# Kernel tuning notes

Measured on AMD Instinct MI355X. Metric: run time of the kernel, lower is better.

Reference implementation:

```python
import math
import jax, jax.numpy as jnp
from jax import lax
import numpy as np

D_MODEL = 1024
BATCH = 8
SEQ = 4096
DEPTH = 2
DEC_BATCH = 8
DEC_SEQ = 64

CHUNK = 64
N_META = 16
EPS = 1e-6
F32 = jnp.float32

SSD_HEADS = 8
SSD_HEAD_DIM = 64
SSD_INNER = SSD_HEADS * SSD_HEAD_DIM
SSD_GROUPS = 2
SSD_STATE = 128
SSD_CONV = 4
SSD_CONV_DIM = SSD_INNER + 2 * SSD_GROUPS * SSD_STATE
SSD_IN = SSD_INNER + SSD_CONV_DIM + SSD_HEADS

RW_HEADS = 8
RW_HEAD_DIM = 64
RW_DIM = RW_HEADS * RW_HEAD_DIM
RW_DECAY_LORA = 64
RW_A_LORA = 64
RW_GATE_LORA = 128
RW_IN = 3 * RW_DIM + RW_DECAY_LORA + RW_A_LORA + RW_GATE_LORA
RW_GN_EPS = 64e-5

HG_HEADS = 4
HG_KEY = 128
HG_VAL = 128
HG_KDIM = HG_HEADS * HG_KEY
HG_VDIM = HG_HEADS * HG_VAL
HG_IN = 2 * HG_KDIM + 2 * HG_VDIM

D_MIX = SSD_INNER + RW_DIM + HG_VDIM
N_IN = SSD_IN + RW_IN + HG_IN
D_FF = -(-8 * D_MODEL // (3 * 256)) * 256
EXP_CLAMP = 60.0


def _split(a, sizes):
    return jnp.split(a, np.cumsum(sizes)[:-1].tolist(), axis=-1)


def _rmsnorm(x, w):
    xf = x.astype(F32)
    y = xf * lax.rsqrt(jnp.mean(jnp.square(xf), -1, keepdims=True) + EPS)
    return (y * w.astype(F32)).astype(x.dtype)


def _group_rmsnorm(x, w, n_groups):
    shp = x.shape
    xf = x.astype(F32).reshape(shp[:-1] + (n_groups, shp[-1] // n_groups))
    y = xf * lax.rsqrt(jnp.mean(jnp.square(xf), -1, keepdims=True) + EPS)
    return y.reshape(shp) * w.astype(F32)


def _group_layernorm(x, w, b, n_groups, eps):
    shp = x.shape
    xf = x.astype(F32).reshape(shp[:-1] + (n_groups, shp[-1] // n_groups))
    mu = jnp.mean(xf, -1, keepdims=True)
    var = jnp.mean(jnp.square(xf - mu), -1, keepdims=True)
    y = (xf - mu) * lax.rsqrt(var + eps)
    return y.reshape(shp) * w.astype(F32) + b.astype(F32)


def _masked_exp(diff, mask):
    return jnp.where(mask, jnp.exp(jnp.where(mask, diff, 0.0)), 0.0)


def _causal_conv(u, buf, w, b):
    up = jnp.concatenate([buf.astype(u.dtype), u], axis=1)
    T = u.shape[1]
    y = sum(up[:, j:j + T] * w[j] for j in range(SSD_CONV)) + b
    return jax.nn.silu(y), up[:, -(SSD_CONV - 1):]


def _token_shift(u, prev, mu):
    shifted = jnp.concatenate([prev[:, None].astype(u.dtype), u[:, :-1]], axis=1)
    return u + (shifted - u) * mu, u[:, -1]


def _ssd_chunk_scan(x, loga, Bm, Cm, h0, chunk):
    b, T = x.shape[:2]
    n = T // chunk
    R = SSD_HEADS // SSD_GROUPS
    mask = jnp.tril(jnp.ones((chunk, chunk), bool))[None, :, :, None, None]

    def blocks(a):
        return jnp.moveaxis(a.astype(F32).reshape((b, n, chunk) + a.shape[2:]), 1, 0)

    def step(h, inp):
        xc, ac, bc, cc = inp
        xg = xc.reshape(b, chunk, SSD_GROUPS, R, SSD_HEAD_DIM)
        cum = jnp.cumsum(ac, axis=1).reshape(b, chunk, SSD_GROUPS, R)
        L = _masked_exp(cum[:, :, None] - cum[:, None], mask)
        cb = jnp.einsum('bign,bjgn->bijg', cc, bc)
        y = jnp.einsum('bijgr,bjgrp->bigrp', L * cb[..., None], xg)
        y = y + jnp.einsum('bign,bgrpn->bigrp', cc, h) * jnp.exp(cum)[..., None]
        h = h * jnp.exp(cum[:, -1])[..., None, None] + jnp.einsum(
            'bjgrp,bjgn->bgrpn', xg * jnp.exp(cum[:, -1:] - cum)[..., None], bc)
        return h, y

    hg0 = h0.astype(F32).reshape(b, SSD_GROUPS, R, SSD_HEAD_DIM, SSD_STATE)
    hT, ys = lax.scan(step, hg0, (blocks(x), blocks(loga), blocks(Bm), blocks(Cm)))
    y = jnp.moveaxis(ys, 0, 1).reshape(b, T, SSD_HEADS, SSD_HEAD_DIM)
    return y, hT.reshape(b, SSD_HEADS, SSD_HEAD_DIM, SSD_STATE)


def _gla_chunk_scan(q, k, v, logf, S0, chunk):
    b, T, H, K = q.shape
    n = T // chunk
    mask = jnp.tril(jnp.ones((chunk, chunk), bool))[None, :, :, None, None]

    def blocks(a):
        return jnp.moveaxis(a.astype(F32).reshape((b, n, chunk) + a.shape[2:]), 1, 0)

    def step(S, inp):
        qc, kc, vc, fc = inp
        cum = jnp.cumsum(fc, axis=1)
        dec = _masked_exp(cum[:, :, None] - cum[:, None], mask)
        A = jnp.einsum('bijhk,bjhk->bijh', dec * qc[:, :, None], kc)
        o = jnp.einsum('bijh,bjhv->bihv', A, vc) + jnp.einsum('bihk,bhkv->bihv', qc * jnp.exp(cum), S)
        S = S * jnp.exp(cum[:, -1])[..., None] + jnp.einsum(
            'bjhk,bjhv->bhkv', kc * jnp.exp(cum[:, -1:] - cum), vc)
        return S, o

    ST, os_ = lax.scan(step, S0.astype(F32), tuple(blocks(a) for a in (q, k, v, logf)))
    return jnp.moveaxis(os_, 0, 1).reshape(b, T, H, v.shape[-1]), ST


def _rwkv7_scan(r, w, k, v, a, bb, S0):
    def step(S, inp):
        rt, wt, kt, vt, at, bt = inp
        sa = jnp.einsum('bhvk,bhk->bhv', S, at)
        S = S * wt[:, :, None, :] + sa[..., None] * bt[:, :, None, :] + vt[..., None] * kt[:, :, None, :]
        return S, jnp.einsum('bhvk,bhk->bhv', S, rt)

    xs = tuple(jnp.moveaxis(t.astype(F32), 1, 0) for t in (r, w, k, v, a, bb))
    ST, outs = lax.scan(step, S0.astype(F32), xs)
    return jnp.moveaxis(outs, 0, 1), ST


def _run_segments(scan_fn, arrays, state, segs):
    outs, start = [], 0
    for length, chunk in segs:
        y, state = scan_fn(*[a[:, start:start + length] for a in arrays], state, chunk)
        outs.append(y)
        start += length
    return jnp.concatenate(outs, axis=1), state


def _lower_bounds(logits):
    s = jax.nn.softmax(logits.astype(F32), axis=0)
    return jnp.cumsum(s, axis=0) - s[0]


def _mixer(h, l, ssm0, conv0, rw0, shift0, hg0, segs, p):
    b, T, _ = h.shape
    proj = jnp.einsum('btd,dn->btn', h, p['w_in'][l])
    z, xbc, dt_raw, rw_in, hg_in = _split(proj, [SSD_INNER, SSD_CONV_DIM, SSD_HEADS, RW_IN, HG_IN])

    xbc, conv_new = _causal_conv(xbc, conv0, p['conv_w'][l], p['conv_b'][l])
    xs, Bm, Cm = _split(xbc.astype(F32), [SSD_INNER, SSD_GROUPS * SSD_STATE, SSD_GROUPS * SSD_STATE])
    dt = jax.nn.softplus(dt_raw.astype(F32) + p['dt_bias'][l])
    loga = -jnp.exp(p['a_log'][l].astype(F32)) * dt
    xh = xs.reshape(b, T, SSD_HEADS, SSD_HEAD_DIM)
    y_ssd, ssm_new = _run_segments(
        _ssd_chunk_scan,
        (xh * dt[..., None], loga, Bm.reshape(b, T, SSD_GROUPS, SSD_STATE), Cm.reshape(b, T, SSD_GROUPS, SSD_STATE)),
        ssm0, segs)
    y_ssd = (y_ssd + p['d_skip'][l][:, None] * xh).reshape(b, T, SSD_INNER)
    y_ssd = _group_rmsnorm(y_ssd * jax.nn.silu(z.astype(F32)), p['ssd_norm_w'][l], SSD_GROUPS)

    rw_in, shift_new = _token_shift(rw_in, shift0, p['rw_mu'][l])
    r, k, v, xw, xa, xg = _split(rw_in.astype(F32), [RW_DIM] * 3 + [RW_DECAY_LORA, RW_A_LORA, RW_GATE_LORA])
    logw = -jax.nn.softplus(-(p['rw_w0'][l] + jnp.tanh(xw) @ p['rw_w2'][l])) - 0.5
    decay = jnp.exp(-jnp.exp(logw))
    a = jax.nn.sigmoid(p['rw_a0'][l] + xa @ p['rw_a2'][l])
    g = jax.nn.sigmoid(xg) @ p['rw_g2'][l]
    heads = lambda t: t.reshape(b, T, RW_HEADS, RW_HEAD_DIM)
    kk = heads(k * p['rw_kk'][l])
    kk = kk * lax.rsqrt(jnp.sum(kk * kk, -1, keepdims=True) + 1e-12)
    k = k * (1.0 + (a - 1.0) * p['rw_ka'][l])
    rh, kh, vh, ah = heads(r), heads(k), heads(v), heads(a)
    o_rw, rw_new = _rwkv7_scan(rh, heads(decay), kh, vh, -kk, kk * ah, rw0)
    o_rw = _group_layernorm(o_rw.reshape(b, T, RW_DIM), p['rw_lnx_w'][l], p['rw_lnx_b'][l], RW_HEADS, RW_GN_EPS)
    bonus = jnp.sum(rh * kh * p['rw_rk'][l].reshape(RW_HEADS, RW_HEAD_DIM), -1, keepdims=True) * vh
    y_rw = (o_rw + bonus.reshape(b, T, RW_DIM)) * g

    q, fz, inp, gg = _split(hg_in.astype(F32), [HG_KDIM, HG_KDIM, HG_VDIM, HG_VDIM])
    lb = _lower_bounds(p['hg_lb_logits'])[l]
    logf = jax.nn.log_sigmoid(fz) + jnp.log1p(lb * jnp.exp(jnp.minimum(-fz, EXP_CLAMP)))
    kg = (1.0 - lb) * jax.nn.sigmoid(-fz)
    hk = lambda t: t.reshape(b, T, HG_HEADS, HG_KEY)
    o_hg, hg_new = _run_segments(
        _gla_chunk_scan, (hk(q), hk(kg), inp.reshape(b, T, HG_HEADS, HG_VAL), hk(logf)), hg0, segs)
    y_hg = _group_rmsnorm(o_hg.reshape(b, T, HG_VDIM), p['hg_norm_w'][l], HG_HEADS) * jax.nn.silu(gg)

    y = jnp.concatenate([y_ssd, y_rw, y_hg], axis=-1).astype(h.dtype)
    out = jnp.einsum('btm,md->btd', y, p['w_out'][l])
    dt_ = h.dtype
    return out, (ssm_new.astype(dt_), conv_new.astype(dt_), rw_new.astype(dt_),
                 shift_new.astype(dt_), hg_new.astype(dt_))


def _swiglu(h, wg, wu, wd):
    return (jax.nn.silu(h @ wg) * (h @ wu)) @ wd


def _trunk(x, states, segs, p):
    new = [[] for _ in range(5)]
    for l in range(DEPTH):
        st = [s[l] for s in states]
        m, ns = _mixer(_rmsnorm(x, p['norm1_w'][l]), l, *st, segs, p)
        x = x + m
        x = x + _swiglu(_rmsnorm(x, p['norm2_w'][l]), p['w_gate'][l], p['w_up'][l], p['w_down'][l])
        for lst, s in zip(new, ns):
            lst.append(s)
    return _rmsnorm(x, p['final_norm_w']), [jnp.stack(lst) for lst in new]


def setup_inputs(seed: int = 0) -> dict:
    k = jax.random.split(jax.random.key(seed), 40)

    def nrm(i, shape, scale):
        return jax.random.normal(k[i], shape, jnp.float32) * scale

    L = DEPTH
    dt0 = jnp.exp(jax.random.uniform(k[12], (L, SSD_HEADS), jnp.float32, math.log(1e-3), math.log(1e-1)))
    return {
        'x_prompt': nrm(0, (BATCH, SEQ, D_MODEL), 1.0),
        'x_sample': nrm(1, (DEC_BATCH, DEC_SEQ, D_MODEL), 1.0),
        'state_ssm': nrm(2, (L, DEC_BATCH, SSD_HEADS, SSD_HEAD_DIM, SSD_STATE), 0.1),
        'state_conv': nrm(3, (L, DEC_BATCH, SSD_CONV - 1, SSD_CONV_DIM), 1.0),
        'state_rwkv': nrm(4, (L, DEC_BATCH, RW_HEADS, RW_HEAD_DIM, RW_HEAD_DIM), 0.1),
        'state_shift': nrm(5, (L, DEC_BATCH, RW_IN), 1.0),
# ... rest of the reference not shown
```

## Files before the change

kernel.hip:

```cpp
#include <hip/hip_runtime.h>
#include <hip/hip_bf16.h>
#include <hip/hip_cooperative_groups.h>
#include <cstdio>
namespace cg = cooperative_groups;

#ifndef MEGA
#define MEGA 1
#endif

typedef unsigned short u16;
using bf16x8 = __attribute__((ext_vector_type(8))) short;
using f32x16 = __attribute__((ext_vector_type(16))) float;
using f32x4v = __attribute__((ext_vector_type(4))) float;

constexpr int DM = 1024;
constexpr int M_TOT = 33408;
constexpr int M_PROMPT = 32896;
constexpr int T_P = 4112;
constexpr int LDP = 5376;
constexpr int N_IN = 5384;
constexpr int D_FF = 2816;
constexpr int NBLK16 = M_TOT / 16;
constexpr int C_Z = 0, C_R = 512, C_GG = 1024, C_XBC = 1536, C_K = 2560, C_V = 3072, C_XW = 3584, C_XA = 3648,
              C_XG = 3712, C_Q = 3840, C_F = 4352, C_I = 4864;
constexpr long O_YP = 0, O_YS = 33554432, O_PSSM = 34078720, O_PCONV = 35127296, O_PRWKV = 35176448,
               O_PSHIFT = 35700736, O_PHGRN = 35729408, O_SSSM = 36777984, O_SCONV = 37826560,
               O_SRWKV = 37875712, O_SSHIFT = 38400000, O_SHGRN = 38428672;

constexpr long OFF_W1T = 0, OFF_WOT = 5505024, OFF_WGU = 7077888, OFF_WDT = 12845056, OFF_W2T = 15728640, OFF_A2T = 15761408, OFF_G2T = 15794176, WB_TOTAL = 15859712;
constexpr long FOFF_RS = 0, FOFF_DTRAW = 33408, FOFF_RKS = 300672, FB_TOTAL = 567936;
struct Params {
  const float *x_prompt, *x_sample, *state_ssm, *state_conv, *state_rwkv, *state_shift, *state_hgrn, *meta,
      *norm1_w, *w_in, *conv_w, *conv_b, *dt_bias, *a_log, *d_skip, *ssd_norm_w, *rw_mu, *rw_w0, *rw_w2, *rw_a0,
      *rw_a2, *rw_g2, *rw_kk, *rw_ka, *rw_rk, *rw_lnx_w, *rw_lnx_b, *hg_lb, *hg_norm_w, *w_out, *norm2_w, *w_gate,
      *w_up, *w_down, *final_w;
  float* out;
  u16 *XB, *PROJ, *WB, *BND, *BND2, *ORW, *RWX;
  float *FB;
  unsigned* bar;
};

__device__ __forceinline__ u16 f2bf(float f) {
  unsigned u = __float_as_uint(f);
  u += 0x7fffu + ((u >> 16) & 1u);
  return (u16)(u >> 16);
}
__device__ __forceinline__ float bf2f(u16 h) { return __uint_as_float(((unsigned)h) << 16); }
__device__ __forceinline__ float frcp_(float x) { return __builtin_amdgcn_rcpf(x); }
__device__ __forceinline__ float sigmoidf_(float x) { return frcp_(1.f + __expf(-x)); }
__device__ __forceinline__ float siluf_(float x) { return x * frcp_(1.f + __expf(-x)); }
__device__ __forceinline__ float softplusf_(float x) { return x > 20.f ? x : log1pf(__expf(x)); }

template <int CTRL>
__device__ __forceinline__ float dppf(float v) {
  return __int_as_float(__builtin_amdgcn_update_dpp(0, __float_as_int(v), CTRL, 0xF, 0xF, true));
}
__device__ __forceinline__ float sum16(float v) {
  v += dppf<0xB1>(v);
  v += dppf<0x4E>(v);
  v += dppf<0x141>(v);
  v += dppf<0x140>(v);
  return v;
}
__device__ __forceinline__ void sum16x2(float& a, float& b) {
  a += dppf<0xB1>(a); b += dppf<0xB1>(b);
  a += dppf<0x4E>(a); b += dppf<0x4E>(b);
  a += dppf<0x141>(a); b += dppf<0x141>(b);
  a += dppf<0x140>(a); b += dppf<0x140>(b);
}
__device__ __forceinline__ float sum64(float v) {
  v = sum16(v);
  v += __shfl_xor(v, 16);
  v += __shfl_xor(v, 32);
  return v;
}

#define NOPK(x) asm("" : "+v"(x))
__device__ __forceinline__ int opaque_tid() {
  int t = threadIdx.x;
  asm volatile("" : "+v"(t));
  return t;
}
__device__ __forceinline__ int opaque_s(int v) {
  asm volatile("" : "+s"(v));
  return v;
}
#define BID opaque_s((int)blockIdx.x)
#define NBLK opaque_s((int)gridDim.x)
__device__ __forceinline__ int seq_base(int s) { return s < 8 ? s * T_P : M_PROMPT + (s - 8) * 64; }
__device__ __forceinline__ int seq_len(int s) { return s < 8 ? T_P : 64; }

__device__ __forceinline__ void phase_embed(const Params& p) {
  const long n4 = (long)M_TOT * 256;
  for (long idx = (long)BID * 256 + threadIdx.x, st_ = (long)NBLK * 256; idx < n4; idx += st_) {
    int m = (int)(idx >> 8), c4 = ((int)idx & 255) * 4;
    const float* src;
    if (m < M_PROMPT) {
      int b = m / T_P, t = m - b * T_P;
      src = (t < 16) ? p.meta + (long)t * DM : p.x_prompt + ((long)b * 4096 + (t - 16)) * DM;
    } else {
      src = p.x_sample + (long)(m - M_PROMPT) * DM;
    }
    float4 v = *(const float4*)(src + c4);
    ushort4 o;
    o.x = f2bf(v.x); o.y = f2bf(v.y); o.z = f2bf(v.z); o.w = f2bf(v.w);
    *(ushort4*)(p.XB + (long)m * DM + c4) = o;
  }
}

template <bool HAS_SCALE>
__device__ __forceinline__ void conv_tile(const float* __restrict__ src, int ldsrc, int srccol0, const float* __restrict__ scale,
                          u16* __restrict__ dst, int K, int k0, int n0, float* tile  ) {
  const int tid = opaque_tid();
  __syncthreads();
  {
    int nn = tid & 63, kb = tid >> 6;
#pragma unroll
    for (int i = 0; i < 16; ++i) {
      int kk = kb + 4 * i;
      float v = src[(long)(k0 + kk) * ldsrc + srccol0 + nn];
      if (HAS_SCALE) v *= scale[k0 + kk];
      tile[kk * 65 + nn] = v;
    }
  }
  __syncthreads();
  {
    int nn = tid >> 2, kq = (tid & 3) * 16;
    u16* d = dst + (long)(n0 + nn) * K + k0 + kq;
#pragma unroll
    for (int j = 0; j < 16; j += 2) {
      unsigned w = f2bf(tile[(kq + j) * 65 + nn]) | ((unsigned)f2bf(tile[(kq + j + 1) * 65 + nn]) << 16);
      *(unsigned*)(d + j) = w;
    }
  }
}

__device__ __forceinline__ int w1_srccol(int n0) {
  if (n0 < 512) return n0;
  if (n0 < 1024) return n0 - 512 + 1544;
  if (n0 < 1536) return n0 - 1024 + 4872;
  if (n0 < 2560) return n0 - 1536 + 512;
  if (n0 < 3840) return n0 - 2560 + 2056;
  return n0 - 3840 + 3336;
}

constexpr int CV_W1 = 16 * 84, CV_WO = 24 * 16, CV_WGU = 16 * 88, CV_WD = 44 * 16;
constexpr int CV_LORA = 32;
constexpr int CV_TOTAL = CV_W1 + CV_WO + CV_WGU + CV_WD + CV_LORA;

__device__ __forceinline__ void phase_convert(const Params& p, int l, float* smem) {
  for (int u = BID, nb_ = NBLK; u < CV_TOTAL; u += nb_) {
    if (u < CV_W1) {
      int kt = u % 16, nt = u / 16;
      conv_tile<true>(p.w_in + (long)l * DM * N_IN, N_IN, w1_srccol(nt * 64), p.norm1_w + l * DM, (p.WB + OFF_W1T), 1024, kt * 64,
                nt * 64, smem);
    } else if (u < CV_W1 + CV_WO) {
      int v = u - CV_W1;
      int kt = v % 24, nt = v / 24;
      conv_tile<false>(p.w_out + (long)l * 1536 * DM, DM, nt * 64, nullptr, (p.WB + OFF_WOT), 1536, kt * 64, nt * 64, smem);
    } else if (u < CV_W1 + CV_WO + CV_WGU) {
      int v = u - CV_W1 - CV_WO;
      int kt = v % 16, nt = v / 16;
      const float* wg = p.w_gate + (long)l * DM * D_FF;
      const float* wu = p.w_up + (long)l * DM * D_FF;
      const float* sc = p.norm2_w + l * DM;
      const int tid = opaque_tid();
      __syncthreads();
      {
        int nn = tid & 63, kb = tid >> 6;
        const float* src = (nn < 32) ? wg : wu;
        int col = nt * 32 + (nn & 31);
#pragma unroll
        for (int i = 0; i < 16; ++i) {
          int kk = kb + 4 * i;
          smem[kk * 65 + nn] = src[(long)(kt * 64 + kk) * D_FF + col] * sc[kt * 64 + kk];
        }
      }
      __syncthreads();
      {
        int nn = tid >> 2, kq = (tid & 3) * 16;
        u16* d = (p.WB + OFF_WGU) + (long)(nt * 64 + nn) * 1024 + kt * 64 + kq;
#pragma unroll
        for (int j = 0; j < 16; j += 2) {
          unsigned w = f2bf(smem[(kq + j) * 65 + nn]) | ((unsigned)f2bf(smem[(kq + j + 1) * 65 + nn]) << 16);
          *(unsigned*)(d + j) = w;
        }
      }
    } else if (u >= CV_W1 + CV_WO + CV_WGU + CV_WD) {
      int v = u - (CV_W1 + CV_WO + CV_WGU + CV_WD);
      const int tid = opaque_tid();
#pragma unroll 4
      for (int i = 0; i < 16; ++i) {
        int e = v * 4096 + i * 256 + tid;
        if (e < 32768) {
          int n = e >> 6, k = e & 63;
          (p.WB + OFF_W2T)[e] = f2bf(p.rw_w2[(long)l * 64 * 512 + k * 512 + n]);
        } else if (e < 65536) {
          int e2 = e - 32768, n = e2 >> 6, k = e2 & 63;
          (p.WB + OFF_A2T)[e2] = f2bf(p.rw_a2[(long)l * 64 * 512 + k * 512 + n]);
        } else {
          int e2 = e - 65536, n = e2 >> 7, k = e2 & 127;
          (p.WB + OFF_G2T)[e2] = f2bf(p.rw_g2[(long)l * 128 * 512 + k * 512 + n]);
        }
      }
    } else {
      int v = u - CV_W1 - CV_WO - CV_WGU;
      int kt = v % 44, nt = v / 44;
      conv_tile<false>(p.w_down + (long)l * D_FF * DM, DM, nt * 64, nullptr, (p.WB + OFF_WDT), D_FF, kt * 64, nt * 64, smem);
    }
  }
}

template <bool WITH_DT>
__device__ __forceinline__ void phase_rowstat(const Params& p, int l, float* smem) {
  const int tid = opaque_tid(), lane = tid & 63, wid = tid >> 6;
  float* dtw = smem;
  if (WITH_DT) {
    __syncthreads();
    const float* w = p.w_in + (long)l * DM * N_IN + 1536;
    const float* nw = p.norm1_w + l * DM;
    for (int i = tid; i < 8192; i += 256) {
// ... 615 lines not shown
  const float dtb = p.dt_bias[l * 8 + h];
  const float aexp = __expf(p.a_log[l * 8 + h]);
  const float dsk = p.d_skip[l * 8 + h];
  const int stt = tid >> 4;
  const int nblk = T / 16;
  uint4 rawb, rawc;
  float xr[4];
  float dtr = 0.f;
  u16 zc = 0, zn = 0;
#define SSD_LOAD(M0)                                                              \
  {                                                                               \
    {                                                                             \
      const u16* prow = p.PROJ + ((long)(M0) + stt) * LDP + C_XBC + g * 128 + skq8; \
      rawb = *(const uint4*)(prow + 512);                                         \
      rawc = *(const uint4*)(prow + 768);                                         \
    }                                                                             \
    {                                                                             \
      const long mr = (long)(M0) + stt;                                           \
      const u16* colx = p.PROJ + mr * LDP + C_XBC + xc_x;                         \
      _Pragma("unroll") for (int j = 0; j < 4; ++j) {                             \
        const long mm = mr - 3 + j;                                               \
        float vx;                                                                 \
        if (mm >= base) vx = bf2f(colx[(long)(j - 3) * LDP]);                     \
        else vx = (s >= 8) ? p.state_conv[((long)l * 8 + (s - 8)) * 3072 + (3 + (int)(mm - base)) * 1024 + xc_x] : 0.f; \
        xr[j] = vx;                                                               \
      }                                                                           \
    }                                                                             \
    if (tid < 16) dtr = (p.FB + FOFF_DTRAW)[((long)(M0) + tid) * 8 + h];                      \
    zn = p.PROJ[((long)(M0) + stt) * LDP + C_Z + h * 64 + q * 16 + (tid & 15)];   \
  }
  SSD_LOAD(base);
  __syncthreads();
  const bool wr = (lane & 15) == 0;
  const int ooff = wr ? rl : (512 + lane);
  const int ostr = wr ? 16 : 0;
  u16 zp = 0;
  for (int blk = 0; blk < nblk; ++blk) {
    const long m0 = base + blk * 16;
    zp = zc;
    zc = zn;
    float* Oc = O_ + (blk & 1) * 256;
    {
      {
        const unsigned bw[4] = {rawb.x, rawb.y, rawb.z, rawb.w}, cwd[4] = {rawc.x, rawc.y, rawc.z, rawc.w};
        float bv[8], cv[8];
#pragma unroll
        for (int e = 0; e < 8; ++e) {
          bv[e] = bf2f((u16)((bw[e >> 1] >> ((e & 1) * 16)) & 0xffff));
          cv[e] = bf2f((u16)((cwd[e >> 1] >> ((e & 1) * 16)) & 0xffff));
        }
        *(float4*)(B_ + stt * 128 + skq8) = make_float4(bv[0], bv[1], bv[2], bv[3]);
        *(float4*)(B_ + stt * 128 + skq8 + 4) = make_float4(bv[4], bv[5], bv[6], bv[7]);
        *(float4*)(C_ + stt * 128 + skq8) = make_float4(cv[0], cv[1], cv[2], cv[3]);
        *(float4*)(C_ + stt * 128 + skq8 + 4) = make_float4(cv[4], cv[5], cv[6], cv[7]);
      }
      {
        float y = cx0 * xr[0] + cx1 * xr[1] + cx2 * xr[2] + cx3 * xr[3] + cxb;
        X_[stt * 16 + (tid & 15)] = siluf_(y);
      }
      if (tid < 16) {
        float dtv = softplusf_(dtr + dtb);
        DT_[tid] = dtv;
        DE_[tid] = __expf(-aexp * dtv);
      }
    }
    __syncthreads();
    if (blk > 0) {
      u16* pz = p.PROJ + (m0 - 16 + stt) * LDP + C_Z + h * 64 + q * 16 + (tid & 15);
      *pz = f2bf(O_[((blk - 1) & 1) * 256 + stt * 16 + (tid & 15)] * siluf_(bf2f(zp)));
    }
    if (blk + 1 < nblk) SSD_LOAD(m0 + 16);
    __builtin_amdgcn_sched_barrier(0);
    {
      float4 b0 = *(const float4*)(B_ + ksl4), b1 = *(const float4*)(B_ + 64 + ksl4);
      float4 c0 = *(const float4*)(C_ + ksl4), c1 = *(const float4*)(C_ + 64 + ksl4);
      float xv = X_[rl], dt = DT_[0], de = DE_[0];
      float yprev = 0.f, xvprev = 0.f;
#pragma unroll
      for (int tt = 0; tt < 16; ++tt) {
        float4 b0n, b1n, c0n, c1n;
        float xvn, dtn, den;
        if (tt + 1 < 16) {
          const int o_ = (tt + 1) * 128;
          b0n = *(const float4*)(B_ + o_ + ksl4); b1n = *(const float4*)(B_ + o_ + 64 + ksl4);
          c0n = *(const float4*)(C_ + o_ + ksl4); c1n = *(const float4*)(C_ + o_ + 64 + ksl4);
          xvn = X_[(tt + 1) * 16 + rl]; dtn = DT_[tt + 1]; den = DE_[tt + 1];
        }
        __builtin_amdgcn_sched_barrier(0);
        const float xd = xv * dt;
        st[0] = fmaf(st[0], de, xd * b0.x); NOPK(st[0]);
        st[1] = fmaf(st[1], de, xd * b0.y); NOPK(st[1]);
        st[2] = fmaf(st[2], de, xd * b0.z); NOPK(st[2]);
        st[3] = fmaf(st[3], de, xd * b0.w); NOPK(st[3]);
        st[4] = fmaf(st[4], de, xd * b1.x); NOPK(st[4]);
        st[5] = fmaf(st[5], de, xd * b1.y); NOPK(st[5]);
        st[6] = fmaf(st[6], de, xd * b1.z); NOPK(st[6]);
        st[7] = fmaf(st[7], de, xd * b1.w); NOPK(st[7]);
        float acc0 = fmaf(st[0], c0.x, fmaf(st[1], c0.y, fmaf(st[2], c0.z, st[3] * c0.w)));
        float acc1 = fmaf(st[4], c1.x, fmaf(st[5], c1.y, fmaf(st[6], c1.z, st[7] * c1.w)));
        float y = acc0 + acc1;
        if (tt & 1) { sum16x2(yprev, y); Oc[ooff + (tt - 1) * ostr] = yprev + dsk * xvprev; Oc[ooff + tt * ostr] = y + dsk * xv; }
        else { yprev = y; xvprev = xv; }
        __builtin_amdgcn_sched_barrier(0);
        if (tt + 1 < 16) { b0 = b0n; b1 = b1n; c0 = c0n; c1 = c1n; xv = xvn; dt = dtn; de = den; }
      }
    }
    __builtin_amdgcn_sched_barrier(0);
    __syncthreads();
  }
  {
    const long m0 = base + (nblk - 1) * 16;
    u16* pz = p.PROJ + (m0 + stt) * LDP + C_Z + h * 64 + q * 16 + (tid & 15);
    *pz = f2bf(O_[((nblk - 1) & 1) * 256 + stt * 16 + (tid & 15)] * siluf_(bf2f(zc)));
  }
  __syncthreads();
#undef SSD_LOAD
  {
    float* o = p.out + (s < 8 ? O_PSSM + (((long)l * 8 + s) * 8 + h) * 8192
                              : O_SSSM + (((long)l * 8 + (s - 8)) * 8 + h) * 8192);
    *(float4*)(o + row * 128 + ksl4) = make_float4(st[0], st[1], st[2], st[3]);
    *(float4*)(o + row * 128 + 64 + ksl4) = make_float4(st[4], st[5], st[6], st[7]);
  }
  if (h == 0 && q == 0) {
    float* o = p.out + (s < 8 ? O_PCONV + ((long)l * 8 + s) * 3072 : O_SCONV + ((long)l * 8 + (s - 8)) * 3072);
    const long lastblk = (long)(base + T) / 16 - 1;
    for (int i = tid; i < 3072; i += 256) {
      int r = i >> 10, c = i & 1023;
      o[i] = (c < 512) ? bf2f(p.PROJ[(long)(base + T - 3 + r) * LDP + C_XBC + c])
                       : bf2f(p.BND2[(lastblk * 3 + r) * 512 + (c - 512)]);
    }
  }
}

__device__ __forceinline__ void phase_scan(const Params& p, int l, float* smem) {
  for (int u = BID, nb_ = NBLK; u < 1536; u += nb_) {
    int sample = u >= 768;
    int v = sample ? u - 768 : u;
    int type = v % 3, w = v / 3;
    if (type == 0) {
      int q = w & 3, h = (w >> 2) & 7, b = w >> 5;
      scan_rwkv(p, l, b + 8 * sample, h, q, smem);
    } else if (type == 1) {
      int q = w & 7, h = (w >> 3) & 3, b = w >> 5;
      scan_hgrn(p, l, b + 8 * sample, h, q, smem);
    } else {
      int q = w & 3, h = (w >> 2) & 7, b = w >> 5;
      scan_ssd(p, l, b + 8 * sample, h, q, smem);
    }
  }
}

__device__ __forceinline__ void phase_post(const Params& p, int l, float* smem) {
  const int tid = opaque_tid(), lane = tid & 63, wid = tid >> 6;
  float* RED = smem;
  constexpr int LDG = 516;
  float* GA = smem + 256;
  for (int blk = BID, nb_ = NBLK; blk < NBLK16; blk += nb_) {
    const long m0 = (long)blk * 16;
    __syncthreads();
    {
      bf16x8 ag[4];
      const u16* arow = p.PROJ + (m0 + (lane & 15)) * LDP + C_XG + (lane >> 4) * 8;
#pragma unroll
      for (int ks = 0; ks < 4; ++ks) ag[ks] = *(const bf16x8*)(arow + ks * 32);
#pragma unroll
      for (int nt = 0; nt < 8; ++nt) {
        const int n = (wid * 8 + nt) * 16 + (lane & 15);
        f32x4v acc = {0.f, 0.f, 0.f, 0.f};
#pragma unroll
        for (int ks = 0; ks < 4; ++ks) {
          bf16x8 bg = *(const bf16x8*)((p.WB + OFF_G2T) + n * 128 + ks * 32 + (lane >> 4) * 8);
          acc = __builtin_amdgcn_mfma_f32_16x16x32_bf16(ag[ks], bg, acc, 0, 0, 0);
        }
#pragma unroll
        for (int r = 0; r < 4; ++r) GA[((lane >> 4) * 4 + r) * LDG + n] = acc[r];
      }
    }
#pragma unroll 1
    for (int c = 0; c < 2; ++c) {
      const int ch = tid + 256 * c, head = wid + 4 * c;
      float ys[16], oh[16];
#pragma unroll
      for (int t = 0; t < 16; ++t) {
        ys[t] = bf2f(p.PROJ[(m0 + t) * LDP + C_Z + ch]);
        oh[t] = bf2f(p.PROJ[(m0 + t) * LDP + C_I + ch]);
      }
#pragma unroll
      for (int t = 0; t < 16; ++t) {
        float a0 = sum64(ys[t] * ys[t]);
        float b0 = sum64(oh[t] * oh[t]);
        if (lane == 0) *(float2*)(RED + (wid * 16 + t) * 2) = make_float2(a0, b0);
      }
      __syncthreads();
      {
        const float nw0 = p.ssd_norm_w[l * 512 + ch];
        const float hw0 = p.hg_norm_w[l * 512 + ch];
        const int pw = (wid >> 1) * 2;
#pragma unroll
        for (int t = 0; t < 16; ++t) {
          float2 r0 = *(const float2*)(RED + (0 * 16 + t) * 2), r1 = *(const float2*)(RED + (1 * 16 + t) * 2);
          float2 r2 = *(const float2*)(RED + (2 * 16 + t) * 2), r3 = *(const float2*)(RED + (3 * 16 + t) * 2);
          float g0 = r0.x + r1.x + r2.x + r3.x;
          float2 pa = *(const float2*)(RED + (pw * 16 + t) * 2), pb = *(const float2*)(RED + ((pw + 1) * 16 + t) * 2);
          float h0 = pa.y + pb.y;
          u16* rowp = p.PROJ + (m0 + t) * LDP;
          rowp[C_Z + ch] = f2bf(ys[t] * rsqrtf(g0 * (1.f / 256.f) + 1e-6f) * nw0);
          float gg0 = bf2f(rowp[C_GG + ch]);
          rowp[C_GG + ch] = f2bf(oh[t] * rsqrtf(h0 * (1.f / 128.f) + 1e-6f) * hw0 * siluf_(gg0));
        }
      }
      {
        float lw = p.rw_lnx_w[l * 512 + ch], lbv = p.rw_lnx_b[l * 512 + ch];
#pragma unroll
        for (int t = 0; t < 16; ++t) {
          float o = bf2f(p.ORW[(m0 + t) * 512 + ch]);
          float mean = sum64(o) * (1.f / 64.f);
          float d = o - mean;
          float var = sum64(d * d) * (1.f / 64.f);
          float ln = d * rsqrtf(var + 64e-5f) * lw + lbv;
          float v = bf2f(p.PROJ[(m0 + t) * LDP + C_V + ch]);
          float bonus = (p.FB + FOFF_RKS)[(m0 + t) * 8 + head] * v;
          p.PROJ[(m0 + t) * LDP + C_R + ch] = f2bf((ln + bonus) * GA[t * LDG + ch]);
        }
      }
      __syncthreads();
    }
  }
}

__device__ __forceinline__ void phase_final(const Params& p) {
  const int tid = opaque_tid(), lane = tid & 63, wid = tid >> 6;
  for (int m = BID * 4 + wid, nb_ = NBLK; m < M_TOT; m += nb_ * 4) {
    float* dst;
    if (m < M_PROMPT) {
      int b = m / T_P, t = m - b * T_P;
      if (t < 16) continue;
      dst = p.out + O_YP + ((long)b * 4096 + (t - 16)) * DM;
    } else {
      dst = p.out + O_YS + (long)(m - M_PROMPT) * DM;
    }
    float x[16];
    float ss = 0.f;
#pragma unroll
    for (int j = 0; j < 2; ++j) {
      uint4 raw = *(const uint4*)(p.XB + (long)m * DM + lane * 8 + 512 * j);
      unsigned wv[4] = {raw.x, raw.y, raw.z, raw.w};
#pragma unroll
      for (int e = 0; e < 8; ++e) {
        x[j * 8 + e] = bf2f((u16)((wv[e >> 1] >> ((e & 1) * 16)) & 0xffff));
        ss += x[j * 8 + e] * x[j * 8 + e];
      }
    }
    ss = sum64(ss);
    float rs = rsqrtf(ss * (1.f / 1024.f) + 1e-6f);
#pragma unroll
    for (int j = 0; j < 2; ++j) {
      int k0 = lane * 8 + 512 * j;
      float4 w0 = *(const float4*)(p.final_w + k0), w1 = *(const float4*)(p.final_w + k0 + 4);
      *(float4*)(dst + k0) = make_float4(x[j * 8 + 0] * rs * w0.x, x[j * 8 + 1] * rs * w0.y, x[j * 8 + 2] * rs * w0.z,
                                         x[j * 8 + 3] * rs * w0.w);
      *(float4*)(dst + k0 + 4) = make_float4(x[j * 8 + 4] * rs * w1.x, x[j * 8 + 5] * rs * w1.y,
                                             x[j * 8 + 6] * rs * w1.z, x[j * 8 + 7] * rs * w1.w);
    }
  }
}


#define XB_TMO      128
#define XB_XCNT(j)  (256  + 64 * (j))
#define XB_XSUB(j)  (1280 + 64 * (j))
#define XB_XGEN(j)  (2304 + 64 * (j))
#define XB_TOP      3328
#define XB_TOPGEN   3392
#define XCD_BAR_WORDS 3456
#define XB_SPIN_CAP (1u << 22)
__device__ __forceinline__ unsigned xb_ld(unsigned* p) { return __hip_atomic_load(p, __ATOMIC_RELAXED, __HIP_MEMORY_SCOPE_AGENT); }
__device__ __forceinline__ unsigned xb_add(unsigned* p, unsigned v) { return __hip_atomic_fetch_add(p, v, __ATOMIC_RELAXED, __HIP_MEMORY_SCOPE_AGENT); }
__device__ __forceinline__ unsigned xb_xcc_id() { return (unsigned)__builtin_amdgcn_s_getreg((3 << 11) | 20) & 0xFu; }
#define XB_SPIN(cond, bar) do { unsigned _sp = 0; while (cond) { __builtin_amdgcn_s_sleep(1); \
    if ((++_sp & 255u) == 0u) { if (xb_ld(&(bar)[XB_TMO])) break; if (_sp > XB_SPIN_CAP) { atomicAdd(&(bar)[XB_TMO], 1u); break; } } } } while (0)

__device__ __forceinline__ void xcd_barrier_post(unsigned* bar) {
  if (threadIdx.x == 0) (void)xb_add(&bar[XB_XCNT(xb_xcc_id())], 1u);
}
__device__ __forceinline__ void xcd_barrier_complete(unsigned* bar, unsigned x, unsigned& nloc, unsigned& nx) {
  const unsigned G = gridDim.x;
  unsigned sum, cnt, mine, sp = 0u;
  for (;;) {
    sum = 0u; cnt = 0u; mine = 0u;
#pragma unroll
    for (unsigned j = 0; j < 16; ++j) { const unsigned c = xb_ld(&bar[XB_XCNT(j)]); sum += c; cnt += (c > 0u) ? 1u : 0u; mine = (j == x) ? c : mine; }
    if (sum == G) break;
    __builtin_amdgcn_s_sleep(1);
    if ((++sp & 255u) == 0u) { if (xb_ld(&bar[XB_TMO])) break; if (sp > XB_SPIN_CAP) { atomicAdd(&bar[XB_TMO], 1u); break; } }
  }
  nloc = mine > 0u ? mine : 1u; nx = cnt > 0u ? cnt : 1u;
}
__device__ __forceinline__ void xcd_barrier(unsigned* bar, volatile unsigned* st) {
  asm volatile("s_waitcnt vmcnt(0)" ::: "memory");
  __syncthreads();
  if (threadIdx.x == 0) {
    __builtin_amdgcn_s_waitcnt(0);
    const unsigned x = xb_xcc_id();
    unsigned nloc = st[0], nx = st[1];
    if (nloc == 0u) { xcd_barrier_complete(bar, x, nloc, nx); st[0] = nloc; st[1] = nx; }
    const unsigned old = xb_add(&bar[XB_XSUB(x)], 1u);
    const unsigned gen = old / nloc;
    if (old + 1u == (gen + 1u) * nloc) {
      __builtin_amdgcn_fence(__ATOMIC_RELEASE, "agent");
      asm volatile("s_waitcnt vmcnt(0)" ::: "memory");
      const unsigned og = xb_add(&bar[XB_TOP], 1u);
      const unsigned tg = og / nx;
      if (og + 1u == (tg + 1u) * nx) xb_add(&bar[XB_TOPGEN], 1u);
      else XB_SPIN(xb_ld(&bar[XB_TOPGEN]) == tg, bar);
      __builtin_amdgcn_fence(__ATOMIC_ACQUIRE, "agent");
      xb_add(&bar[XB_XGEN(x)], 1u);
      asm volatile("s_waitcnt vmcnt(0)" ::: "memory");
    } else {
      XB_SPIN(xb_ld(&bar[XB_XGEN(x)]) == gen, bar);
      __builtin_amdgcn_fence(__ATOMIC_ACQUIRE, "agent");
      asm volatile("s_waitcnt vmcnt(0)" ::: "memory");
    }
  }
  __syncthreads();
}

constexpr int SMEM_BYTES = 40960;
__device__ __forceinline__ void run_phase(const Params& p, int ph, char* smem) {
  if (ph == 0) { phase_embed(p); return; }
  if (ph == 19) { phase_final(p); return; }
  int l = (ph - 1) / 9, s = (ph - 1) % 9;
  float* fs = (float*)smem;
  switch (s) {
    case 0: phase_convert(p, l, fs); phase_rowstat<true>(p, l, fs); break;
    case 1: phase_gemm<1>(p, p.XB, DM, (p.WB + OFF_W1T), 1024, LDP / 128, smem); break;
    case 2: phase_pre(p, l, fs); break;
    case 3: phase_scan(p, l, fs); break;
    case 4: phase_post(p, l, fs); break;
    case 5: phase_gemm<2>(p, p.PROJ, LDP, (p.WB + OFF_WOT), 1536, 8, smem); break;
    case 6: phase_rowstat<false>(p, l, fs); break;
    case 7: phase_gemm<3>(p, p.XB, DM, (p.WB + OFF_WGU), 1024, 44, smem); break;
    case 8: phase_gemm<2>(p, p.PROJ, D_FF, (p.WB + OFF_WDT), D_FF, 8, smem); break;
  }
}
constexpr int N_PHASES = 20;

#if MEGA
__global__ void __launch_bounds__(256, 3) k_mega(Params p) {
  __shared__ __attribute__((aligned(16))) char smem[SMEM_BYTES];
  __shared__ uint4 xb_words;
  if (threadIdx.x == 0) { xb_words = make_uint4(0u, 0u, 0u, 0u); }
  __syncthreads();
  cg::grid_group grid = cg::this_grid();
  float* fs = (float*)smem;
  volatile unsigned* xst = (volatile unsigned*)&xb_words;
  xcd_barrier_post(p.bar);
  phase_embed(p);
  grid.sync();
#define GSYNC() do { unsigned* b_ = p.bar; asm volatile("" : "+s"(b_)); xcd_barrier(b_, xst); } while (0)
  {
    const int L0_ = 0;
    int l = opaque_s(L0_);
    phase_convert(p, l, fs);
    phase_rowstat<true>(p, l, fs);
    GSYNC();
    l = opaque_s(l);
    phase_gemm<1>(p, p.XB, DM, (p.WB + OFF_W1T), 1024, LDP / 128, smem);
    GSYNC();
    l = opaque_s(l);
    phase_pre(p, l, fs);
    GSYNC();
    l = opaque_s(l);
    phase_scan(p, l, fs);
    GSYNC();
    l = opaque_s(l);
    phase_post(p, l, fs);
    GSYNC();
    l = opaque_s(l);
// ... 96 lines not shown
```

Measured before the change: 7.598 ms.

## Remap post-scan normalisation to row-per-16-lanes with 8-wide vector loads

Reorganises phase_post so each group of 16 threads owns one token row and handles 8 contiguous channels per load with 128-bit vector accesses, instead of one channel per thread across 16 rows with scalar u16 loads. The group RMSNorm and RWKV GroupNorm reductions become intra-row DPP reductions (sum16/sum8), which removes the shared-memory reduction buffer and its extra barriers. This is meant to cut scattered 2-byte global traffic and synchronisation in the post-mixer normalisation. The price is more registers per thread and reliance on the DPP row-reduction lane patterns matching the new channel grouping.

New measurement: 7.284 ms. 1.04x faster.

```diff
diff --git a/kernel.hip b/kernel.hip
--- a/kernel.hip
+++ b/kernel.hip
@@ -67,6 +67,31 @@
   a += dppf<0x4E>(a); b += dppf<0x4E>(b);
   a += dppf<0x141>(a); b += dppf<0x141>(b);
   a += dppf<0x140>(a); b += dppf<0x140>(b);
+}
+
+__device__ __forceinline__ float sum8(float v) {
+  v += dppf<0xB1>(v);
+  v += dppf<0x4E>(v);
+  v += dppf<0x141>(v);
+  return v;
+}
+__device__ __forceinline__ void unpack8(const uint4& r, float* f) {
+  f[0] = __uint_as_float(r.x << 16); f[1] = __uint_as_float(r.x & 0xffff0000u);
+  f[2] = __uint_as_float(r.y << 16); f[3] = __uint_as_float(r.y & 0xffff0000u);
+  f[4] = __uint_as_float(r.z << 16); f[5] = __uint_as_float(r.z & 0xffff0000u);
+  f[6] = __uint_as_float(r.w << 16); f[7] = __uint_as_float(r.w & 0xffff0000u);
+}
+__device__ __forceinline__ uint4 pack8(const float* f) {
+  uint4 r;
+  r.x = f2bf(f[0]) | ((unsigned)f2bf(f[1]) << 16);
+  r.y = f2bf(f[2]) | ((unsigned)f2bf(f[3]) << 16);
+  r.z = f2bf(f[4]) | ((unsigned)f2bf(f[5]) << 16);
+  r.w = f2bf(f[6]) | ((unsigned)f2bf(f[7]) << 16);
+  return r;
+}
+__device__ __forceinline__ void ld8(const float* p, float* f) {
+  float4 a = *(const float4*)p, b = *(const float4*)(p + 4);
+  f[0] = a.x; f[1] = a.y; f[2] = a.z; f[3] = a.w; f[4] = b.x; f[5] = b.y; f[6] = b.z; f[7] = b.w;
 }
 __device__ __forceinline__ float sum64(float v) {
   v = sum16(v);
@@ -988,11 +1013,12 @@
 
 __device__ __forceinline__ void phase_post(const Params& p, int l, float* smem) {
   const int tid = opaque_tid(), lane = tid & 63, wid = tid >> 6;
-  float* RED = smem;
   constexpr int LDG = 516;
-  float* GA = smem + 256;
+  float* GA = smem;
+  const int T = tid >> 4, Q = tid & 15;
   for (int blk = BID, nb_ = NBLK; blk < NBLK16; blk += nb_) {
     const long m0 = (long)blk * 16;
+    const long m = m0 + T;
     __syncthreads();
     {
       bf16x8 ag[4];
@@ -1012,54 +1038,66 @@
         for (int r = 0; r < 4; ++r) GA[((lane >> 4) * 4 + r) * LDG + n] = acc[r];
       }
     }
+    __syncthreads();
+    u16* row = p.PROJ + m * LDP;
 #pragma unroll 1
-    for (int c = 0; c < 2; ++c) {
-      const int ch = tid + 256 * c, head = wid + 4 * c;
-      float ys[16], oh[16];
-#pragma unroll
-      for (int t = 0; t < 16; ++t) {
-        ys[t] = bf2f(p.PROJ[(m0 + t) * LDP + C_Z + ch]);
-        oh[t] = bf2f(p.PROJ[(m0 + t) * LDP + C_I + ch]);
-      }
-#pragma unroll
-      for (int t = 0; t < 16; ++t) {
-        float a0 = sum64(ys[t] * ys[t]);
-        float b0 = sum64(oh[t] * oh[t]);
-        if (lane == 0) *(float2*)(RED + (wid * 16 + t) * 2) = make_float2(a0, b0);
-      }
-      __syncthreads();
+    for (int g = 0; g < 2; ++g) {
+      float y0[8], y1[8], w[8];
+      const int c0 = g * 256 + Q * 8, c1 = c0 + 128;
+      unpack8(*(const uint4*)(row + C_Z + c0), y0);
+      unpack8(*(const uint4*)(row + C_Z + c1), y1);
+      float ss = 0.f;
+#pragma unroll
+      for (int e = 0; e < 8; ++e) ss += y0[e] * y0[e] + y1[e] * y1[e];
+      ss = sum16(ss);
+      const float rs = rsqrtf(ss * (1.f / 256.f) + 1e-6f);
+      ld8(p.ssd_norm_w + l * 512 + c0, w);
+#pragma unroll
+      for (int e = 0; e < 8; ++e) y0[e] = y0[e] * rs * w[e];
+      ld8(p.ssd_norm_w + l * 512 + c1, w);
+#pragma unroll
+      for (int e = 0; e < 8; ++e) y1[e] = y1[e] * rs * w[e];
+      *(uint4*)(row + C_Z + c0) = pack8(y0);
+      *(uint4*)(row + C_Z + c1) = pack8(y1);
+    }
+#pragma unroll 1
+    for (int j = 0; j < 4; ++j) {
+      const int c0 = j * 128 + Q * 8;
       {
-        const float nw0 = p.ssd_norm_w[l * 512 + ch];
-        const float hw0 = p.hg_norm_w[l * 512 + ch];
-        const int pw = (wid >> 1) * 2;
-#pragma unroll
-        for (int t = 0; t < 16; ++t) {
-          float2 r0 = *(const float2*)(RED + (0 * 16 + t) * 2), r1 = *(const float2*)(RED + (1 * 16 + t) * 2);
-          float2 r2 = *(const float2*)(RED + (2 * 16 + t) * 2), r3 = *(const float2*)(RED + (3 * 16 + t) * 2);
-          float g0 = r0.x + r1.x + r2.x + r3.x;
-          float2 pa = *(const float2*)(RED + (pw * 16 + t) * 2), pb = *(const float2*)(RED + ((pw + 1) * 16 + t) * 2);
-          float h0 = pa.y + pb.y;
-          u16* rowp = p.PROJ + (m0 + t) * LDP;
-          rowp[C_Z + ch] = f2bf(ys[t] * rsqrtf(g0 * (1.f / 256.f) + 1e-6f) * nw0);
-          float gg0 = bf2f(rowp[C_GG + ch]);
-          rowp[C_GG + ch] = f2bf(oh[t] * rsqrtf(h0 * (1.f / 128.f) + 1e-6f) * hw0 * siluf_(gg0));
-        }
+        float oh[8], gg[8], w[8];
+        unpack8(*(const uint4*)(row + C_I + c0), oh);
+        unpack8(*(const uint4*)(row + C_GG + c0), gg);
+        float ss = 0.f;
+#pragma unroll
+        for (int e = 0; e < 8; ++e) ss += oh[e] * oh[e];
+        ss = sum16(ss);
+        const float rs = rsqrtf(ss * (1.f / 128.f) + 1e-6f);
+        ld8(p.hg_norm_w + l * 512 + c0, w);
+#pragma unroll
+        for (int e = 0; e < 8; ++e) oh[e] = oh[e] * rs * w[e] * siluf_(gg[e]);
+        *(uint4*)(row + C_GG + c0) = pack8(oh);
       }
       {
-        float lw = p.rw_lnx_w[l * 512 + ch], lbv = p.rw_lnx_b[l * 512 + ch];
-#pragma unroll
-        for (int t = 0; t < 16; ++t) {
-          float o = bf2f(p.ORW[(m0 + t) * 512 + ch]);
-          float mean = sum64(o) * (1.f / 64.f);
-          float d = o - mean;
-          float var = sum64(d * d) * (1.f / 64.f);
-          float ln = d * rsqrtf(var + 64e-5f) * lw + lbv;
-          float v = bf2f(p.PROJ[(m0 + t) * LDP + C_V + ch]);
-          float bonus = (p.FB + FOFF_RKS)[(m0 + t) * 8 + head] * v;
-          p.PROJ[(m0 + t) * LDP + C_R + ch] = f2bf((ln + bonus) * GA[t * LDG + ch]);
-        }
-      }
-      __syncthreads();
+        float o[8], v[8], w[8], bb[8], ga[8];
+        const int head = j * 2 + (Q >> 3);
+        unpack8(*(const uint4*)(p.ORW + m * 512 + c0), o);
+        unpack8(*(const uint4*)(row + C_V + c0), v);
+        float sm = 0.f;
+#pragma unroll
+        for (int e = 0; e < 8; ++e) sm += o[e];
+        const float mean = sum8(sm) * (1.f / 64.f);
+        float sv = 0.f;
+#pragma unroll
+        for (int e = 0; e < 8; ++e) { o[e] -= mean; sv += o[e] * o[e]; }
+        const float rstd = rsqrtf(sum8(sv) * (1.f / 64.f) + 64e-5f);
+        const float rks = (p.FB + FOFF_RKS)[m * 8 + head];
+        ld8(p.rw_lnx_w + l * 512 + c0, w);
+        ld8(p.rw_lnx_b + l * 512 + c0, bb);
+        ld8(GA + T * LDG + c0, ga);
+#pragma unroll
+        for (int e = 0; e < 8; ++e) o[e] = (o[e] * rstd * w[e] + bb[e] + rks * v[e]) * ga[e];
+        *(uint4*)(row + C_R + c0) = pack8(o);
+      }
     }
   }
 }
```
